# Kernel tuning notes

Hardware: AMD Instinct MI355X
Metric: run time of the kernel (lower is better)

The kernel has to match this reference:

```python
import math
import jax
import jax.numpy as jnp
from jax import lax

D_MODEL = 1024
BATCH = 16
SEQ = 256
DEPTH = 4
DEC_BATCH = 2
DEC_SEQ = 1024
PAST_LEN = 512

GRID_W = 64
CHUNK = 64
Q_BLOCK = 128
CONV_K = 5
ROPE_THETA = 10000.0
EPS = 1e-6
F32 = jnp.float32

GDN_HEADS = 4
GDN_DK = 64
GDN_DV = 64
SSD_HEADS = 4
SSD_P = 64
SSD_GROUPS = 2
SSD_N = 64
MLA_HEADS = 4
MLA_Q_LORA = 192
MLA_KV_LORA = 128
MLA_NOPE = 64
MLA_ROPE = 32
MLA_V = 64
GQA_HEADS = 4
GQA_KV_HEADS = 2
GQA_HD = 64
N_EXPERTS = 16
EXPERT_FF = 512
EC_FACTOR = 2

MIX_WIDTH = GDN_HEADS * GDN_DV + SSD_HEADS * SSD_P + MLA_HEADS * MLA_V + GQA_HEADS * GQA_HD
DEEPNORM_ALPHA = (2 * DEPTH) ** 0.25
DEEPNORM_BETA = (8 * DEPTH) ** -0.25

IN_SPLITS = (
    GDN_HEADS * GDN_DK, GDN_HEADS * GDN_DK, GDN_HEADS * GDN_DV, GDN_HEADS * GDN_DV,
    2 * GDN_HEADS, 2 * GDN_HEADS,
    SSD_HEADS * SSD_P, SSD_HEADS * SSD_P + 2 * SSD_GROUPS * SSD_N, 2 * SSD_HEADS,
    MLA_Q_LORA, MLA_KV_LORA, MLA_ROPE,
    GQA_HEADS * GQA_HD, GQA_KV_HEADS * GQA_HD, GQA_KV_HEADS * GQA_HD,
)
IN_WIDTH = sum(IN_SPLITS)


def _split(x, sizes):
    outs, start = [], 0
    for s in sizes:
        outs.append(x[..., start:start + s])
        start += s
    return outs


def rms_norm(x, g):
    x32 = x.astype(F32)
    y = x32 * lax.rsqrt(jnp.mean(x32 * x32, axis=-1, keepdims=True) + EPS)
    return (y * g.astype(F32)).astype(x.dtype)


def l2_norm(x):
    x32 = x.astype(F32)
    return x32 * lax.rsqrt(jnp.sum(x32 * x32, axis=-1, keepdims=True) + EPS)


def layer_norm(x, g, b):
    x32 = x.astype(F32)
    xc = x32 - jnp.mean(x32, axis=-1, keepdims=True)
    var = jnp.mean(xc * xc, axis=-1, keepdims=True)
    return (xc * lax.rsqrt(var + EPS) * g.astype(F32) + b.astype(F32)).astype(x.dtype)


def depthwise_conv(x, w):
    k = w.shape[0]
    return lax.conv_general_dilated(x, w[:, None, :], window_strides=(1,), padding=[(k // 2, k // 2)],
                                    dimension_numbers=('NWC', 'WIO', 'NWC'), feature_group_count=x.shape[-1])


def grid_positions(rows):
    return jnp.repeat(jnp.arange(rows), GRID_W), jnp.tile(jnp.arange(GRID_W), rows)


def apply_axial_rope(x, pos):
    row, col = pos
    half = x.shape[-1] // 2
    inv_freq = ROPE_THETA ** (-jnp.arange(0, half, 2, dtype=F32) / half)

    def rotate(xa, p):
        ang = p.astype(F32)[:, None] * inv_freq
        cos, sin = jnp.cos(ang)[:, None, :], jnp.sin(ang)[:, None, :]
        x1, x2 = jnp.split(xa.astype(F32), 2, axis=-1)
        return jnp.concatenate([x1 * cos - x2 * sin, x1 * sin + x2 * cos], axis=-1)

    return jnp.concatenate([rotate(x[..., :half], row), rotate(x[..., half:], col)], axis=-1).astype(x.dtype)


def block_attention(q, k, v, scale):
    bsz, tq = q.shape[:2]
    qb = jnp.swapaxes(q.reshape(bsz, tq // Q_BLOCK, Q_BLOCK, *q.shape[2:]), 0, 1)

    def one_block(qi):
        s = jnp.einsum('bqhrd,bkhd->bhrqk', qi, k).astype(F32) * scale
        prob = jax.nn.softmax(s, axis=-1).astype(v.dtype)
        return jnp.einsum('bhrqk,bkhd->bqhrd', prob, v)

    o = lax.map(one_block, qb)
    return jnp.swapaxes(o, 0, 1).reshape(bsz, tq, *o.shape[3:])


def delta_rule_chunked(q, k, v, beta, glog, s0):
    bsz, t, h, dk = q.shape
    n = t // CHUNK

    def chunks(a):
        a = a.astype(F32).reshape(bsz, n, CHUNK, h, -1)
        return jnp.transpose(a, (1, 0, 3, 2, 4))

    q, k, v = chunks(q) * dk ** -0.5, chunks(k), chunks(v)
    beta = chunks(beta[..., None])[..., 0]
    g = jnp.cumsum(chunks(glog[..., None])[..., 0], axis=-1)
    incl = jnp.tril(jnp.ones((CHUNK, CHUNK), bool))
    strict = jnp.tril(jnp.ones((CHUNK, CHUNK), bool), -1)
    diff = g[..., :, None] - g[..., None, :]
    decay = jnp.where(incl, jnp.exp(jnp.where(incl, diff, 0.0)), 0.0)
    lmat = jnp.where(strict, beta[..., :, None] * jnp.einsum('nbhck,nbhsk->nbhcs', k, k) * decay, 0.0)
    eye = jnp.eye(CHUNK, dtype=F32)
    tmat = lax.linalg.triangular_solve(eye + lmat, jnp.broadcast_to(eye, lmat.shape),
                                       left_side=True, lower=True, unit_diagonal=True)
    u = tmat @ (beta[..., None] * v)
    w = tmat @ (beta[..., None] * jnp.exp(g)[..., None] * k)
    qk = jnp.einsum('nbhck,nbhsk->nbhcs', q, k) * decay

    def step(s, inp):
        q_i, k_i, u_i, w_i, g_i, qk_i = inp
        v_new = u_i - w_i @ s
        o_i = (q_i * jnp.exp(g_i)[..., None]) @ s + qk_i @ v_new
        g_last = g_i[..., -1]
        k_dec = k_i * jnp.exp(g_last[..., None] - g_i)[..., None]
        s = s * jnp.exp(g_last)[..., None, None] + jnp.einsum('bhck,bhcv->bhkv', k_dec, v_new)
        return s, o_i

    s_final, o = lax.scan(step, s0.astype(F32), (q, k, u, w, g, qk))
    return jnp.transpose(o, (1, 0, 3, 2, 4)).reshape(bsz, t, h, -1), s_final


def ssd_chunked(x, a, bm, cm, h0):
    bsz, t, h, p = x.shape
    g_, n_ = bm.shape[2:]
    r = h // g_
    nc = t // CHUNK
    x = x.reshape(bsz, nc, CHUNK, g_, r, p)
    a_cum = jnp.cumsum(a.reshape(bsz, nc, CHUNK, g_, r), axis=2)
    bm = bm.reshape(bsz, nc, CHUNK, g_, n_)
    cm = cm.reshape(bsz, nc, CHUNK, g_, n_)
    incl = jnp.tril(jnp.ones((CHUNK, CHUNK), bool))[:, :, None, None]
    seg = a_cum[:, :, :, None] - a_cum[:, :, None, :]
    lmat = jnp.where(incl, jnp.exp(jnp.where(incl, seg, 0.0)), 0.0)
    cb = jnp.einsum('bclgn,bcsgn->bclsg', cm, bm)
    y_diag = jnp.einsum('bclsg,bclsgr,bcsgrp->bclgrp', cb, lmat, x)
    decay_to_end = jnp.exp(a_cum[:, :, -1:] - a_cum)
    chunk_states = jnp.einsum('bcsgn,bcsgr,bcsgrp->bcgrpn', bm, decay_to_end, x)
    chunk_decay = jnp.exp(a_cum[:, :, -1])

    def step(hs, inp):
        st, dec = inp
        return hs * dec[..., None, None] + st, hs

    h_final, h_enter = lax.scan(step, h0.astype(F32).reshape(bsz, g_, r, p, n_),
                                (jnp.moveaxis(chunk_states, 1, 0), jnp.moveaxis(chunk_decay, 1, 0)))
    h_enter = jnp.moveaxis(h_enter, 0, 1)
    y_off = jnp.einsum('bclgn,bcgrpn,bclgr->bclgrp', cm, h_enter, jnp.exp(a_cum))
    return (y_diag + y_off).reshape(bsz, t, h, p), h_final.reshape(bsz, h, p, n_)


def gated_deltanet(q, k, v, gate, b, a, conv_w, a_log, dt_bias, norm_w, s0):
    bsz, t, _ = q.shape
    qkv = jax.nn.silu(depthwise_conv(jnp.concatenate([q, k, v], axis=-1), conv_w))
    q, k, v = _split(qkv, (GDN_HEADS * GDN_DK, GDN_HEADS * GDN_DK, GDN_HEADS * GDN_DV))
    q = l2_norm(q.reshape(bsz, t, GDN_HEADS, GDN_DK))
    k = l2_norm(k.reshape(bsz, t, GDN_HEADS, GDN_DK))
    v = v.reshape(bsz, t, GDN_HEADS, GDN_DV)
    beta = jax.nn.sigmoid(b.astype(F32)).reshape(bsz, t, 2, GDN_HEADS)
    glog = -jnp.exp(a_log.astype(F32)) * jax.nn.softplus(
        a.astype(F32).reshape(bsz, t, 2, GDN_HEADS) + dt_bias.astype(F32))
    flip = lambda z: jnp.flip(z, axis=1)
    o_f, s_f = delta_rule_chunked(q, k, v, beta[:, :, 0], glog[:, :, 0], s0[:, 0])
    o_b, s_b = delta_rule_chunked(flip(q), flip(k), flip(v), flip(beta[:, :, 1]), flip(glog[:, :, 1]), s0[:, 1])
    o = rms_norm(o_f + flip(o_b), norm_w) * jax.nn.silu(gate.astype(F32).reshape(bsz, t, GDN_HEADS, GDN_DV))
    return o.reshape(bsz, t, GDN_HEADS * GDN_DV).astype(gate.dtype), jnp.stack([s_f, s_b], axis=1)


def mamba2_ssd(z, xbc, dt, conv_w, conv_b, a_log, dt_bias, d_skip, norm_w, h0):
    bsz, t, _ = z.shape
    xbc = jax.nn.silu(depthwise_conv(xbc, conv_w) + conv_b)
    x, bm, cm = _split(xbc, (SSD_HEADS * SSD_P, SSD_GROUPS * SSD_N, SSD_GROUPS * SSD_N))
    x = x.astype(F32).reshape(bsz, t, SSD_HEADS, SSD_P)
    bm = bm.astype(F32).reshape(bsz, t, SSD_GROUPS, SSD_N)
    cm = cm.astype(F32).reshape(bsz, t, SSD_GROUPS, SSD_N)
    dt = jax.nn.softplus(dt.astype(F32).reshape(bsz, t, 2, SSD_HEADS) + dt_bias.astype(F32))
    a = -jnp.exp(a_log.astype(F32))
    flip = lambda u: jnp.flip(u, axis=1)
    y_f, h_f = ssd_chunked(x * dt[:, :, 0, :, None], a[0] * dt[:, :, 0], bm, cm, h0[:, 0])
    y_b, h_b = ssd_chunked(flip(x * dt[:, :, 1, :, None]), flip(a[1] * dt[:, :, 1]), flip(bm), flip(cm), h0[:, 1])
    y = y_f + flip(y_b) + d_skip.astype(F32)[:, None] * x
    y = rms_norm(y * jax.nn.silu(z.astype(F32).reshape(bsz, t, SSD_HEADS, SSD_P)), norm_w)
    return y.reshape(bsz, t, SSD_HEADS * SSD_P).astype(z.dtype), jnp.stack([h_f, h_b], axis=1)


def mla_expand(ckv_n, krope, w_ukv):
    bsz, length, _ = ckv_n.shape
    kv = (ckv_n @ w_ukv).reshape(bsz, length, MLA_HEADS, MLA_NOPE + MLA_V)
    k_rope = jnp.broadcast_to(krope[:, :, None, :], (bsz, length, MLA_HEADS, MLA_ROPE)).astype(kv.dtype)
    return jnp.concatenate([kv[..., :MLA_NOPE], k_rope], axis=-1), kv[..., MLA_NOPE:]


def expert_choice_ffn(h, w_router, w_gate, w_up, w_down):
    bsz, t, _ = h.shape
    cap = EC_FACTOR * t // N_EXPERTS
    aff = jax.nn.softmax((h @ w_router).astype(F32), axis=-1)
    top_aff, top_idx = lax.top_k(jnp.swapaxes(aff, 1, 2), cap)
    xs = jax.vmap(lambda hb, ib: hb[ib])(h, top_idx)
    gt = jnp.einsum('becd,edf->becf', xs, w_gate)
    up = jnp.einsum('becd,edf->becf', xs, w_up)
    y = jnp.einsum('becf,efd->becd', jax.nn.silu(gt) * up, w_down) * top_aff[..., None].astype(h.dtype)
    b_idx = jnp.arange(bsz)[:, None, None]
# ... rest of the reference not shown
```

## Files before the change

kernel.hip:

```cpp
#include <hip/hip_runtime.h>
#include <hip/hip_bf16.h>
#include <hip/hip_cooperative_groups.h>
#include <cstdio>
namespace cg = cooperative_groups;

typedef __attribute__((ext_vector_type(8))) short bf16x8;
typedef __attribute__((ext_vector_type(4))) short bf16x4;
typedef __attribute__((ext_vector_type(4))) float f32x4;
typedef unsigned short u16;
typedef __attribute__((ext_vector_type(4))) unsigned int u32x4;

#define DEV __device__ __forceinline__

constexpr int NT = 6144;
constexpr int NKR = 7168;
constexpr int NP = 2688;
constexpr int NIN = 2680;
constexpr float EPSF = 1e-6f;
constexpr float ALPHA = 1.681792830507429f;

constexpr int C_GQ = 0, C_GK = 256, C_GV = 512, C_GG = 768, C_GB = 1024, C_GA = 1032, C_SZ = 1040, C_SX = 1296,
              C_SDT = 1808, C_CQ = 1816, C_CKV = 2008, C_KR = 2136, C_AQ = 2168, C_AK = 2424, C_AV = 2552;

constexpr size_t OUT_Y = 0, OUT_SGDN = 6291456, OUT_SSSD = 8388608, OUT_CKV = 10485760, OUT_KROPE = 12582912,
                 OUT_GK = 13107200, OUT_GV = 15204352;

constexpr size_t al256(size_t x) { return (x + 255) & ~size_t(255); }
constexpr size_t OFF_MODPART = 0;
constexpr size_t OFF_MOD = OFF_MODPART + al256(16ull * 4 * 3 * 6144 * 4);
constexpr size_t OFF_XCUR = OFF_MOD + al256(4ull * 3 * 6144 * 4);
constexpr size_t OFF_HMOD = OFF_XCUR + al256((size_t)NT * 1024 * 4);
constexpr size_t OFF_PROJ = OFF_HMOD + al256((size_t)NT * 1024 * 2);
constexpr size_t OFF_GQ = OFF_PROJ + al256((size_t)NT * NP * 4);
constexpr size_t OFF_GK = OFF_GQ + al256((size_t)NT * 256 * 4);
constexpr size_t OFF_GV = OFF_GK + al256((size_t)NT * 256 * 4);
constexpr size_t OFF_GBETA = OFF_GV + al256((size_t)NT * 256 * 4);
constexpr size_t OFF_GGLOG = OFF_GBETA + al256((size_t)NT * 8 * 4);
constexpr size_t OFF_SDT = OFF_GGLOG + al256((size_t)NT * 8 * 4);
constexpr size_t OFF_SA = OFF_SDT + al256((size_t)NT * 8 * 4);
constexpr size_t OFF_SX = OFF_SA + al256((size_t)NT * 8 * 4);
constexpr size_t OFF_AQ = OFF_SX + al256((size_t)NT * 512 * 4);
constexpr size_t OFF_AKV = OFF_AQ + al256((size_t)NT * 192 * 2);
constexpr size_t OFF_QCRAW = OFF_AKV + al256((size_t)NKR * 128 * 2);
constexpr size_t OFF_KMLA = OFF_QCRAW + al256((size_t)NT * 384 * 4);
constexpr size_t OFF_VTMLA = OFF_KMLA + al256((size_t)NKR * 4 * 96 * 2);
constexpr size_t OFF_QG = OFF_VTMLA + al256((size_t)4 * 64 * NKR * 2);
constexpr size_t OFF_KG = OFF_QG + al256((size_t)NT * 256 * 2);
constexpr size_t OFF_VTG = OFF_KG + al256((size_t)NKR * 128 * 2);
constexpr size_t OFF_GC = OFF_VTG + al256((size_t)2 * 64 * NKR * 2);
constexpr size_t OFF_QKBUF = OFF_GC + al256((size_t)2 * 8 * NT * 4);
constexpr size_t OFF_TBUF = OFF_QKBUF + al256((size_t)2 * 768 * 4096 * 4);
constexpr size_t OFF_OBUF = OFF_TBUF + al256((size_t)768 * 4096 * 4);
constexpr size_t OFF_YCAT = OFF_OBUF + al256((size_t)4 * NT * 256 * 4);
constexpr size_t OFF_MIX = OFF_YCAT + al256((size_t)NT * 1024 * 2);
constexpr size_t OFF_H2 = OFF_MIX + al256((size_t)NT * 1024 * 4);
constexpr size_t OFF_AFF = OFF_H2 + al256((size_t)NT * 1024 * 2);
constexpr size_t OFF_SELROW = OFF_AFF + al256((size_t)NT * 16 * 4);
constexpr size_t OFF_SELW = OFF_SELROW + al256((size_t)16 * 768 * 4);
constexpr size_t OFF_HBUF = OFF_SELW + al256((size_t)16 * 768 * 4);
constexpr size_t OFF_FFN = OFF_HBUF + al256((size_t)16 * 768 * 512 * 2);
constexpr size_t OFF_VGRM = OFF_FFN + al256((size_t)NT * 1024 * 4);
constexpr size_t OFF_WIN = OFF_VGRM + al256((size_t)NKR * 128 * 2);
constexpr size_t OFF_WOUT = OFF_WIN + al256((size_t)4 * NP * 1024 * 2);
constexpr size_t OFF_WUQ = OFF_WOUT + al256((size_t)4 * 1024 * 1024 * 2);
constexpr size_t OFF_WUKV = OFF_WUQ + al256((size_t)4 * 384 * 192 * 2);
constexpr size_t OFF_WGATE = OFF_WUKV + al256((size_t)4 * 512 * 128 * 2);
constexpr size_t OFF_WUP = OFF_WGATE + al256((size_t)64 * 512 * 1024 * 2);
constexpr size_t OFF_WDOWN = OFF_WUP + al256((size_t)64 * 512 * 1024 * 2);
constexpr size_t OFF_BAR = OFF_WDOWN + al256((size_t)64 * 1024 * 512 * 2);
constexpr size_t WS_TOTAL = OFF_BAR + al256(4096 * 4);

constexpr int SMEM_BYTES = 65536 + 1024;

struct P {
  const float* in[38];
  float* out;
  char* ws;
};
typedef const float* cfptr;
#define AS4 __attribute__((address_space(4)))
struct PX {
  const AS4 char* ka;
  char* ws;
  int tid, bid, nblk;
  DEV const float* in(int i) const { return *(const AS4 cfptr*)(ka + 8 * i); }
  DEV float* out() const { return (float*)*(const AS4 cfptr*)(ka + 304); }
};
DEV PX relaunder(const PX& q) {
  PX r;
  const AS4 char* k = (const AS4 char*)__builtin_amdgcn_kernarg_segment_ptr();
  asm volatile("" : "+s"(k));
  r.ka = k;
  r.ws = (char*)*(const AS4 cfptr*)(k + 312);
  int t = threadIdx.x, b = blockIdx.x, n = gridDim.x;
  asm volatile("" : "+v"(t));
  asm volatile("" : "+s"(b));
  asm volatile("" : "+s"(n));
  r.tid = t; r.bid = b; r.nblk = n;
  return r;
}
enum {
  I_XP = 0, I_XS, I_SGDN, I_SSSD, I_CKV, I_KROPE, I_CGK, I_CGV, I_C, I_CCTX, I_WADA, I_BADA, I_WIN, I_GCONV, I_GALOG,
  I_GDTB, I_GNORM, I_SCONVW, I_SCONVB, I_SALOG, I_SDTB, I_SD, I_SNORM, I_MQN, I_WUQ, I_MKVN, I_WUKV, I_GQN, I_GKN, I_WOUT,
  I_LN1G, I_LN1B, I_ROUTER, I_EGATE, I_EUP, I_EDOWN, I_LN2G, I_LN2B
};

typedef __attribute__((ext_vector_type(2))) float f32x2;
typedef __attribute__((ext_vector_type(2))) __bf16 bf16x2_t;
DEV unsigned pk_bf16(float a, float b) {
  f32x2 v = {a, b};
  bf16x2_t r = __builtin_convertvector(v, bf16x2_t);
  return *(unsigned*)&r;
}
DEV u16 f2bf(float f) { return (u16)(pk_bf16(f, 0.f) & 0xffffu); }
DEV float bf2f(u16 h) { return __uint_as_float(((unsigned)h) << 16); }
#define DPP_ADD(v, CTRL) ((v) + __int_as_float(__builtin_amdgcn_update_dpp(0, __float_as_int(v), (CTRL), 0xf, 0xf, true)))
DEV float row16_sum(float v) {
  v = DPP_ADD(v, 0xB1);
  v = DPP_ADD(v, 0x4E);
  v = DPP_ADD(v, 0x141);
  v = DPP_ADD(v, 0x140);
  return v;
}
// ... 337 lines not shown
  }
}

DEV void phase_inproj(const PX& p0, char* smem, int l) {
  const PX p = relaunder(p0);
  const u16* A = (const u16*)(p.ws + OFF_HMOD);
  const u16* W = (const u16*)(p.ws + OFF_WIN) + (size_t)l * NP * 1024;
  float* proj = (float*)(p.ws + OFF_PROJ);
  const int vx = p.bid & 7, lb = p.bid >> 3, nlb = p.nblk >> 3;
  for (int it = lb; it < 3 * 21; it += nlb) {
    const int nt_ = it % 21, mt_ = vx * 3 + it / 21;
    const int m0 = mt_ * 256, n0 = nt_ * 128;
    gemm_tile<8, 2>(p, smem, A, 1024, nullptr, m0, W + (size_t)n0 * 1024, nullptr, 1024, false,
              [=](auto& acc, int wm, int wn, int lane) {
#pragma unroll
                for (int mt = 0; mt < 8; ++mt)
#pragma unroll
                  for (int nt = 0; nt < 4; ++nt)
#pragma unroll
                    for (int j = 0; j < 4; ++j) {
                      int row = m0 + wm * 128 + mt * 16 + (lane >> 4) * 4 + j;
                      int col = n0 + wn * 64 + nt * 16 + (lane & 15);
                      proj[(size_t)row * NP + col] = acc[mt][nt][j];
                    }
              });
  }
}

DEV float rope_apply(float v, float pv, bool first, float pos, float invf) {
  float ang = pos * invf;
  float cs = cosf(ang), sn = sinf(ang);
  return first ? (v * cs - pv * sn) : (pv * sn + v * cs);
}

DEV void phase_post(const PX& p0, char* smem, int l) {
  const PX p = relaunder(p0);
  const int tid = p.tid, lane = tid & 63, wave = tid >> 6;
  const float* proj = (const float*)(p.ws + OFF_PROJ);
  float* gq = (float*)(p.ws + OFF_GQ);
  float* gk = (float*)(p.ws + OFF_GK);
  float* gv = (float*)(p.ws + OFF_GV);
  float* gbeta = (float*)(p.ws + OFF_GBETA);
  float* gglog = (float*)(p.ws + OFF_GGLOG);
  float* sdt = (float*)(p.ws + OFF_SDT);
  float* sa = (float*)(p.ws + OFF_SA);
  float* sx = (float*)(p.ws + OFF_SX);
  u16* Aq = (u16*)(p.ws + OFF_AQ);
  u16* Akv = (u16*)(p.ws + OFF_AKV);
  u16* Kmla = (u16*)(p.ws + OFF_KMLA);
  u16* Qg = (u16*)(p.ws + OFF_QG);
  u16* Kg = (u16*)(p.ws + OFF_KG);
  u16* Vrm = (u16*)(p.ws + OFF_VGRM);
  const float LOGTH = 9.210340371976184f;
  for (int job = p.bid * 4 + wave; job < NT + 1024; job += p.nblk * 4) {
    if (job < NT) {
      const int r = job;
      int seq, t, L, ci;
      row_info(r, seq, t, L, ci);
      const bool latent = r >= 4096;
      const int b = latent ? seq - 16 : seq;
      const int keyrow = latent ? (4096 + b * 1536 + 512 + t) : r;
      const float* pr = proj + (size_t)r * NP;
      float msk[5];
      int toff[5];
#pragma unroll
      for (int j = 0; j < 5; ++j) {
        const int tt = t + j - 2;
        const bool ok = (tt >= 0) && (tt < L);
        msk[j] = ok ? 1.f : 0.f;
        toff[j] = ok ? (j - 2) * NP : 0;
      }
      const float* gw = p.in(I_GCONV) + (size_t)l * 5 * 768;
#pragma unroll
      for (int q = 0; q < 12; ++q) {
        const int c = q * 64 + lane;
        float a = 0.f;
#pragma unroll
        for (int j = 0; j < 5; ++j) a += (gw[j * 768 + c] * msk[j]) * pr[toff[j] + c];
        float v = siluf(a);
        if (q < 8) {
          float ss = wave_sum(v * v);
          v *= rsqrtf(ss + EPSF);
        }
        float* dst = q < 4 ? gq : (q < 8 ? gk : gv);
        dst[(size_t)r * 256 + (q & 3) * 64 + lane] = v;
      }
      const float* sw = p.in(I_SCONVW) + (size_t)l * 5 * 512;
      const float* sb = p.in(I_SCONVB) + (size_t)l * 512;
#pragma unroll
      for (int q = 0; q < 8; ++q) {
        const int c = q * 64 + lane;
        float a = sb[c];
#pragma unroll
        for (int j = 0; j < 5; ++j) a += (sw[j * 512 + c] * msk[j]) * pr[toff[j] + C_SX + c];
        sx[(size_t)r * 512 + c] = siluf(a);
      }
      if (lane < 8) {
        gbeta[r * 8 + lane] = sigmoidf(pr[C_GB + lane]);
        gglog[r * 8 + lane] = -expf(p.in(I_GALOG)[l * 8 + lane]) * softplusf(pr[C_GA + lane] + p.in(I_GDTB)[l * 8 + lane]);
        float d = softplusf(pr[C_SDT + lane] + p.in(I_SDTB)[l * 8 + lane]);
        sdt[r * 8 + lane] = d;
        sa[r * 8 + lane] = -expf(p.in(I_SALOG)[l * 8 + lane]) * d;
      }
      {
        float q0 = pr[C_CQ + lane], q1 = pr[C_CQ + 64 + lane], q2 = pr[C_CQ + 128 + lane];
        float k0 = pr[C_CKV + lane], k1 = pr[C_CKV + 64 + lane];
        float sq = wave_sum(q0 * q0 + q1 * q1 + q2 * q2);
        float skv = wave_sum(k0 * k0 + k1 * k1);
        float rq = rsqrtf(sq * (1.f / 192.f) + EPSF), rkv = rsqrtf(skv * (1.f / 128.f) + EPSF);
        const float* qn = p.in(I_MQN) + l * 192;
        Aq[(size_t)r * 192 + lane] = f2bf(q0 * rq * qn[lane]);
        Aq[(size_t)r * 192 + 64 + lane] = f2bf(q1 * rq * qn[64 + lane]);
        Aq[(size_t)r * 192 + 128 + lane] = f2bf(q2 * rq * qn[128 + lane]);
        const float* kn = p.in(I_MKVN) + l * 128;
        float c0 = k0 * rkv * kn[lane], c1 = k1 * rkv * kn[64 + lane];
        Akv[(size_t)keyrow * 128 + lane] = f2bf(c0);
        Akv[(size_t)keyrow * 128 + 64 + lane] = f2bf(c1);
        if (!latent) {
          float* o = p.out() + OUT_CKV + ((size_t)(b * 4 + l) * 256 + t) * 128;
          o[lane] = c0;
          o[64 + lane] = c1;
        }
      }
      {
        float v = lane < 32 ? pr[C_KR + lane] : 0.f;
        if (!latent && lane < 32) p.out()[OUT_KROPE + ((size_t)(b * 4 + l) * 256 + t) * 32 + lane] = v;
        if (latent) {
          int within = lane & 15, i = within & 7;
          float pv = __shfl_xor(v, 8);
          float pos = (lane & 16) ? (float)(t & 63) : (float)(t >> 6);
          float invf = expf(-LOGTH * (float)(2 * i) / 16.f);
          v = rope_apply(v, pv, within < 8, pos, invf);
        }
        if (lane < 32) {
          u16 hv = f2bf(v);
#pragma unroll
          for (int h = 0; h < 4; ++h) Kmla[((size_t)keyrow * 4 + h) * 96 + 64 + lane] = hv;
        }
      }
      {
        const int within = lane & 31, i = within & 15;
        const float pos = (lane & 32) ? (float)(t & 63) : (float)(t >> 6);
        const float invf = expf(-LOGTH * (float)(2 * i) / 32.f);
        float cs = 1.f, sn = 0.f;
        if (latent) { float ang = pos * invf; cs = cosf(ang); sn = sinf(ang); }
        const float gqn = p.in(I_GQN)[l * 64 + lane], gkn = p.in(I_GKN)[l * 64 + lane];
#pragma unroll
        for (int h = 0; h < 4; ++h) {
          float v = pr[C_AQ + h * 64 + lane];
          float ms = wave_sum(v * v) * (1.f / 64.f);
          v = v * rsqrtf(ms + EPSF) * gqn;
          float pv = __shfl_xor(v, 16);
          if (latent) v = (within < 16) ? (v * cs - pv * sn) : (pv * sn + v * cs);
          Qg[(size_t)r * 256 + h * 64 + lane] = f2bf(v);
        }
#pragma unroll
        for (int h = 0; h < 2; ++h) {
          float v = pr[C_AK + h * 64 + lane];
          float ms = wave_sum(v * v) * (1.f / 64.f);
          v = v * rsqrtf(ms + EPSF) * gkn;
          if (!latent) p.out()[OUT_GK + ((size_t)(b * 4 + l) * 256 + t) * 128 + h * 64 + lane] = v;
          float pv = __shfl_xor(v, 16);
          if (latent) v = (within < 16) ? (v * cs - pv * sn) : (pv * sn + v * cs);
          Kg[(size_t)keyrow * 128 + h * 64 + lane] = f2bf(v);
          float vv = pr[C_AV + h * 64 + lane];
          if (!latent) p.out()[OUT_GV + ((size_t)(b * 4 + l) * 256 + t) * 128 + h * 64 + lane] = vv;
          Vrm[(size_t)keyrow * 128 + h * 64 + lane] = f2bf(vv);
        }
      }
    } else {
      const int q = job - NT;
      const int b = q >> 9, j = q & 511;
      const int keyrow = 4096 + b * 1536 + j;
      const size_t cb = ((size_t)(b * 4 + l) * 512 + j);
#pragma unroll
      for (int h = 0; h < 2; ++h) {
        int c = h * 64 + lane;
        Akv[(size_t)keyrow * 128 + c] = f2bf(p.in(I_CKV)[cb * 128 + c]);
        Kg[(size_t)keyrow * 128 + c] = f2bf(p.in(I_CGK)[cb * 128 + c]);
        Vrm[(size_t)keyrow * 128 + c] = f2bf(p.in(I_CGV)[cb * 128 + c]);
      }
      if (lane < 32) {
        u16 hv = f2bf(p.in(I_KROPE)[cb * 32 + lane]);
#pragma unroll
        for (int h = 0; h < 4; ++h) Kmla[((size_t)keyrow * 4 + h) * 96 + 64 + lane] = hv;
      }
    }
  }
}

template <int kind>
DEV void chunk_pre(const PX& p, char* smem, int item, int l) {
  int tid_l = p.tid;
  asm volatile("" : "+v"(tid_l));
  const int tid = tid_l, lane = tid & 63, wave = tid >> 6;
  const int g = lane >> 4, c = lane & 15;
  float* Qs = (float*)smem;
  float* Ks = Qs + 64 * 68;
  float* Ls = Ks + 64 * 68;
  float* gcs = Ls + 64 * 68;
  float* betas = gcs + 64;
  const int h = item & 3, dir = (item >> 2) & 1, cidx = item >> 3;
  int seq, n;
  if (cidx < 64) { seq = cidx >> 2; n = cidx & 3; } else { seq = 16 + ((cidx - 64) >> 4); n = (cidx - 64) & 15; }
  const int L = seq_len(seq), rb = seq_rowbase(seq);
  __syncthreads();
  {
    int i = tid >> 2, part = tid & 3;
    int pos = n * 64 + i;
    int t = dir ? (L - 1 - pos) : pos;
    int r = rb + t;
    const float *qsrc, *ksrc;
    if (kind == 0) {
      qsrc = (const float*)(p.ws + OFF_GQ) + (size_t)r * 256 + h * 64;
      ksrc = (const float*)(p.ws + OFF_GK) + (size_t)r * 256 + h * 64;
    } else {
      const float* sxr = (const float*)(p.ws + OFF_SX) + (size_t)r * 512;
      qsrc = sxr + 384 + (h >> 1) * 64;
      ksrc = sxr + 256 + (h >> 1) * 64;
    }
#pragma unroll
    for (int u = 0; u < 4; ++u) {
      *(float4*)&Qs[i * 68 + part * 16 + u * 4] = *(const float4*)&qsrc[part * 16 + u * 4];
      *(float4*)&Ks[i * 68 + part * 16 + u * 4] = *(const float4*)&ksrc[part * 16 + u * 4];
    }
  }
  float* GC = (float*)(p.ws + OFF_GC) + (size_t)(kind * 8 + dir * 4 + h) * NT;
  if (wave == 0) {
    int pos = n * 64 + lane;
    int t = dir ? (L - 1 - pos) : pos;
    int r = rb + t;
    float gl = (kind == 0) ? ((const float*)(p.ws + OFF_GGLOG))[r * 8 + dir * 4 + h] : ((const float*)(p.ws + OFF_SA))[r * 8 + dir * 4 + h];
    float v = gl;
#pragma unroll
    for (int o = 1; o < 64; o <<= 1) {
      float u = __shfl_up(v, o);
      if (lane >= o) v += u;
    }
    gcs[lane] = v;
    GC[r] = v;
    betas[lane] = (kind == 0) ? ((const float*)(p.ws + OFF_GBETA))[r * 8 + dir * 4 + h] : 0.f;
  }
  __syncthreads();
  const float scale = (kind == 0) ? 0.125f : 1.f;
  float* QKb = (float*)(p.ws + OFF_QKBUF) + ((size_t)kind * 768 + item) * 4096;
#pragma unroll
  for (int nt = 0; nt < 4; ++nt) {
    f32x4 a1 = {0, 0, 0, 0}, a2 = {0, 0, 0, 0};
    if (nt <= wave) {
#pragma unroll
      for (int ks = 0; ks < 16; ++ks) {
        float qa = Qs[(wave * 16 + c) * 68 + ks * 4 + g];
        float ka = Ks[(wave * 16 + c) * 68 + ks * 4 + g];
        float kb = Ks[(nt * 16 + c) * 68 + ks * 4 + g];
        a1 = __builtin_amdgcn_mfma_f32_16x16x4f32(qa, kb, a1, 0, 0, 0);
        if (kind == 0) a2 = __builtin_amdgcn_mfma_f32_16x16x4f32(ka, kb, a2, 0, 0, 0);
      }
    }
#pragma unroll
    for (int j = 0; j < 4; ++j) {
      int row = wave * 16 + g * 4 + j, col = nt * 16 + c;
      float dec = (col <= row) ? expf(gcs[row] - gcs[col]) : 0.f;
      QKb[row * 64 + col] = (col <= row) ? a1[j] * scale * dec : 0.f;
      if (kind == 0) Ls[row * 68 + col] = (col < row) ? betas[row] * a2[j] * dec : 0.f;
    }
  }
  if (kind == 0) {
    __syncthreads();
    if (wave == 0) {
      float* Tb = (float*)(p.ws + OFF_TBUF) + (size_t)item * 4096;
      float t[64];
#pragma unroll
      for (int cc = 0; cc < 64; ++cc) {
        float a = (cc == lane) ? 1.f : 0.f;
#pragma unroll
        for (int s = 0; s < cc; ++s) a -= Ls[cc * 68 + s] * t[s];
        t[cc] = a;
        Tb[cc * 64 + lane] = a;
        __builtin_amdgcn_sched_barrier(0);
      }
    }
  }
}

template <int kind>
DEV void chunk_scan(const PX& p, char* smem, int seq, int dir, int h, int dvq, int l) {
  int tid_l = p.tid;
  asm volatile("" : "+v"(tid_l));
  const int tid = tid_l, lane = tid & 63, wave = tid >> 6;
  const int g = lane >> 4, c = lane & 15;
  float* Sl = (float*)smem;
  float* Rb = Sl + 1024;
  float* Vn = Rb + 1024;
  float* gcs = Vn + 1024;
  float* betas = gcs + 64;
  float* egs = betas + 64;
  float* decs = egs + 64;
  float* Kl = decs + 64;
  const int L = seq_len(seq), rb = seq_rowbase(seq), nch = L >> 6;
  const bool latent = seq >= 16;
  const int b = latent ? seq - 16 : seq;
  const int dv0 = dvq * 16;
  const float scale = (kind == 0) ? 0.125f : 1.f;
  f32x4 S;
#pragma unroll
  for (int j = 0; j < 4; ++j) {
    int dk = wave * 16 + g * 4 + j;
    float v = 0.f;
    if (latent) {
      size_t base = ((size_t)((b * 4 + l) * 2 + dir) * 4 + h) * 4096;
      v = (kind == 0) ? p.in(I_SGDN)[base + dk * 64 + dv0 + c] : p.in(I_SSSD)[base + (size_t)(dv0 + c) * 64 + dk];
    }
    S[j] = v;
  }
  __syncthreads();
// ... 195 lines not shown
  constexpr int NKC = (64 * (DQK / 8)) / 256;
  u32x4 kreg[NKC], vreg[2];
  int klds[NKC], vlds[2];
  const u16* kgp[NKC];
  const u16* vgp[2];
#pragma unroll
  for (int i = 0; i < NKC; ++i) {
    int id = tid + 256 * i;
    int row = id / (DQK / 8), ch = id % (DQK / 8);
    klds[i] = row * KSTR + ch * 8;
    kgp[i] = Kgl + (size_t)row * kstride + ch * 8;
    kreg[i] = *(const u32x4*)kgp[i];
  }
#pragma unroll
  for (int i = 0; i < 2; ++i) {
    int id = tid + 256 * i;
    int row = id >> 3, ch = id & 7;
    vlds[i] = row * 72 + ch * 8;
    vgp[i] = Vgl + (size_t)row * NKR + ch * 8;
    vreg[i] = *(const u32x4*)vgp[i];
  }
  for (int kt0 = 0; kt0 < Lk; kt0 += 64) {
    __syncthreads();
#pragma unroll
    for (int i = 0; i < NKC; ++i) *(u32x4*)&Ks[klds[i]] = kreg[i];
#pragma unroll
    for (int i = 0; i < 2; ++i) *(u32x4*)&Vs[vlds[i]] = vreg[i];
    __syncthreads();
    {
      const int kn = (kt0 + 64 < Lk) ? kt0 + 64 : kt0;
#pragma unroll
      for (int i = 0; i < NKC; ++i) kreg[i] = *(const u32x4*)(kgp[i] + (size_t)kn * kstride);
#pragma unroll
      for (int i = 0; i < 2; ++i) vreg[i] = *(const u32x4*)(vgp[i] + kn);
    }
    f32x4 s[4];
#pragma unroll
    for (int kt = 0; kt < 4; ++kt) {
      s[kt] = f32x4{0, 0, 0, 0};
#pragma unroll
      for (int ks = 0; ks < NKS; ++ks) {
        bf16x8 kfr = *(const bf16x8*)&Ks[(kt * 16 + c) * KSTR + ks * 32 + g * 8];
        s[kt] = __builtin_amdgcn_mfma_f32_16x16x32_bf16(kfr, qf[ks], s[kt], 0, 0, 0);
      }
    }
    float mx = -1e30f;
#pragma unroll
    for (int kt = 0; kt < 4; ++kt)
#pragma unroll
      for (int j = 0; j < 4; ++j) mx = fmaxf(mx, s[kt][j]);
    mx = fmaxf(mx, __shfl_xor(mx, 16));
    mx = fmaxf(mx, __shfl_xor(mx, 32));
    float mnew = fmaxf(m, mx);
    float alpha = exp2f(m - mnew);
    m = mnew;
    float ls = 0.f;
#pragma unroll
    for (int kt = 0; kt < 4; ++kt)
#pragma unroll
      for (int j = 0; j < 4; ++j) {
        float e = exp2f(s[kt][j] - mnew);
        s[kt][j] = e;
        ls += e;
      }
    lsum = lsum * alpha + ls;
#pragma unroll
    for (int d = 0; d < 4; ++d)
#pragma unroll
      for (int j = 0; j < 4; ++j) o[d][j] *= alpha;
#pragma unroll
    for (int kk = 0; kk < 2; ++kk) {
      u32x4 pfu;
      pfu[0] = pk_bf16(s[2 * kk][0], s[2 * kk][1]);
      pfu[1] = pk_bf16(s[2 * kk][2], s[2 * kk][3]);
      pfu[2] = pk_bf16(s[2 * kk + 1][0], s[2 * kk + 1][1]);
      pfu[3] = pk_bf16(s[2 * kk + 1][2], s[2 * kk + 1][3]);
      bf16x8 pf = *(bf16x8*)&pfu;
#pragma unroll
      for (int d = 0; d < 4; ++d) {
        bf16x4 lo = *(const bf16x4*)&Vs[(d * 16 + c) * 72 + kk * 32 + g * 4];
        bf16x4 hi = *(const bf16x4*)&Vs[(d * 16 + c) * 72 + kk * 32 + 16 + g * 4];
        bf16x8 vf;
        vf[0] = lo[0]; vf[1] = lo[1]; vf[2] = lo[2]; vf[3] = lo[3];
        vf[4] = hi[0]; vf[5] = hi[1]; vf[6] = hi[2]; vf[7] = hi[3];
        o[d] = __builtin_amdgcn_mfma_f32_16x16x32_bf16(vf, pf, o[d], 0, 0, 0);
      }
    }
  }
  lsum += __shfl_xor(lsum, 16);
  lsum += __shfl_xor(lsum, 32);
  const float inv = 1.f / lsum;
  u16* yc = (u16*)(p.ws + OFF_YCAT) + (size_t)r * 1024 + (MLA ? 512 : 768) + head * 64;
#pragma unroll
  for (int d = 0; d < 4; ++d) {
    bf16x4 v;
#pragma unroll
    for (int j = 0; j < 4; ++j) v[j] = (short)f2bf(o[d][j] * inv);
    *(bf16x4*)&yc[d * 16 + g * 4] = v;
  }
}

DEV void phase_p2b(const PX& p0, char* smem, int l) {
  const PX p = relaunder(p0);
  unsigned* ctr = (unsigned*)(p.ws + OFF_BAR) + 3616 + l;
  volatile int* s_item = (volatile int*)(smem + SMEM_BYTES - 16);
  for (;;) {
    __syncthreads();
    if (p.tid == 0) *s_item = (int)xb_add(ctr, 1u);
    __syncthreads();
    const int it = *s_item;
    if (it >= 768 + 768 + 224 + 144 + 224) break;
    if (it >= 768 + 768 + 224 + 144) {
      const int id = it - (768 + 768 + 224 + 144);
      const int kt = id >> 1, kvh = id & 1;
      u16* Tl = (u16*)smem;
      const u16* Vrm = (const u16*)(p.ws + OFF_VGRM);
      u16* VTg = (u16*)(p.ws + OFF_VTG);
      const int tid = p.tid;
#pragma unroll
      for (int i = 0; i < 2; ++i) {
        int cid = tid + 256 * i;
        int key = cid >> 3, ch = cid & 7;
        *(u32x4*)&Tl[key * 72 + ch * 8] = *(const u32x4*)&Vrm[(size_t)(kt * 64 + key) * 128 + kvh * 64 + ch * 8];
      }
      __syncthreads();
#pragma unroll
      for (int i = 0; i < 2; ++i) {
        int cid = tid + 256 * i;
        int dv = cid >> 3, k8 = cid & 7;
        u32x4 o;
#pragma unroll
        for (int e = 0; e < 4; ++e) {
          unsigned lo = Tl[(k8 * 8 + 2 * e) * 72 + dv], hi = Tl[(k8 * 8 + 2 * e + 1) * 72 + dv];
          o[e] = lo | (hi << 16);
        }
        *(u32x4*)&VTg[(size_t)(kvh * 64 + dv) * NKR + kt * 64 + k8 * 8] = o;
      }
      continue;
    }
    if (it < 768) {
      chunk_pre<0>(p, smem, it, l);
    } else if (it < 1536) {
      chunk_pre<1>(p, smem, it - 768, l);
    } else if (it < 1536 + 224) {
      int id = it - 1536;
      const int m0 = (id >> 2) * 128, n0 = (id & 3) * 128;
      const u16* W = (const u16*)(p.ws + OFF_WUKV) + (size_t)l * 512 * 128;
      u16* Kmla = (u16*)(p.ws + OFF_KMLA);
      u16* VT = (u16*)(p.ws + OFF_VTMLA);
      gemm_tile<4, 4>(p, smem, (const u16*)(p.ws + OFF_AKV), 128, nullptr, m0, W + (size_t)n0 * 128, nullptr, 128, false,
                [=](auto& acc, int wm, int wn, int lane) {
                  const int hh = n0 >> 7;
                  u16* Tv = (u16*)smem;
                  if (wn == 0) {
#pragma unroll
                    for (int mt = 0; mt < 4; ++mt)
#pragma unroll
                      for (int nt = 0; nt < 4; ++nt)
#pragma unroll
                        for (int j = 0; j < 4; ++j) {
                          int keyrow = m0 + wm * 64 + mt * 16 + (lane >> 4) * 4 + j;
                          int w = nt * 16 + (lane & 15);
                          Kmla[((size_t)keyrow * 4 + hh) * 96 + w] = f2bf(acc[mt][nt][j]);
                        }
                  } else {
#pragma unroll
                    for (int mt = 0; mt < 4; ++mt)
#pragma unroll
                      for (int nt = 0; nt < 4; ++nt) {
                        int keyl = wm * 64 + mt * 16 + (lane >> 4) * 4;
                        int dv = nt * 16 + (lane & 15);
                        uint2 v;
                        v.x = pk_bf16(acc[mt][nt][0], acc[mt][nt][1]);
                        v.y = pk_bf16(acc[mt][nt][2], acc[mt][nt][3]);
                        *(uint2*)&Tv[dv * 136 + keyl] = v;
                      }
                  }
                  __syncthreads();
                  {
                    const int tid = p.tid;
#pragma unroll
                    for (int i = 0; i < 4; ++i) {
                      int cid = tid + 256 * i;
                      int dv = cid >> 4, ch = cid & 15;
                      *(u32x4*)&VT[(size_t)(hh * 64 + dv) * NKR + m0 + ch * 8] = *(const u32x4*)&Tv[dv * 136 + ch * 8];
                    }
                  }
                });
    } else {
      int id = it - 1536 - 224;
      const int m0 = (id / 3) * 128, n0 = (id % 3) * 128;
      const u16* W = (const u16*)(p.ws + OFF_WUQ) + (size_t)l * 384 * 192;
      float* qc = (float*)(p.ws + OFF_QCRAW);
      gemm_tile<4, 2>(p, smem, (const u16*)(p.ws + OFF_AQ), 192, nullptr, m0, W + (size_t)n0 * 192, nullptr, 192, false,
                [=](auto& acc, int wm, int wn, int lane) {
#pragma unroll
                  for (int mt = 0; mt < 4; ++mt)
#pragma unroll
                    for (int nt = 0; nt < 4; ++nt)
#pragma unroll
                      for (int j = 0; j < 4; ++j) {
                        int row = m0 + wm * 64 + mt * 16 + (lane >> 4) * 4 + j;
                        int col = n0 + wn * 64 + nt * 16 + (lane & 15);
                        qc[(size_t)row * 384 + col] = acc[mt][nt][j];
                      }
                });
    }
  }
}

DEV void phase_p2c(const PX& p0, char* smem, int l) {
  const PX p = relaunder(p0);
  unsigned* ctr = (unsigned*)(p.ws + OFF_BAR) + 3600 + l;
  volatile int* s_item = (volatile int*)(smem + SMEM_BYTES - 16);
  for (;;) {
    __syncthreads();
    if (p.tid == 0) *s_item = (int)xb_add(ctr, 1u);
    __syncthreads();
    const int it = *s_item;
    if (it >= 1920) break;
    int id = it;
    if (id < 128) { attn_item<96, true>(p, smem, 16 + (id >> 6), (id >> 4) & 3, id & 15); continue; }
    id -= 128;
    if (id < 128) { attn_item<64, false>(p, smem, 16 + (id >> 6), (id >> 4) & 3, id & 15); continue; }
    id -= 128;
    if (id < 64) { chunk_scan<0>(p, smem, 16 + (id >> 5), (id >> 4) & 1, (id >> 2) & 3, id & 3, l); continue; }
    id -= 64;
    if (id < 64) { chunk_scan<1>(p, smem, 16 + (id >> 5), (id >> 4) & 1, (id >> 2) & 3, id & 3, l); continue; }
    id -= 64;
    if (id < 256) { attn_item<96, true>(p, smem, id >> 4, (id >> 2) & 3, id & 3); continue; }
    id -= 256;
    if (id < 256) { attn_item<64, false>(p, smem, id >> 4, (id >> 2) & 3, id & 3); continue; }
    id -= 256;
    if (id < 512) { chunk_scan<0>(p, smem, id >> 5, (id >> 4) & 1, (id >> 2) & 3, id & 3, l); continue; }
    id -= 512;
    chunk_scan<1>(p, smem, id >> 5, (id >> 4) & 1, (id >> 2) & 3, id & 3, l);
  }
}

DEV void phase_combine(const PX& p0, int l) {
  const PX p = relaunder(p0);
  const int tid = p.tid, lane = tid & 63, wave = tid >> 6;
  const float* Ob = (const float*)(p.ws + OFF_OBUF);
  const float* proj = (const float*)(p.ws + OFF_PROJ);
  const float* sx = (const float*)(p.ws + OFF_SX);
  u16* yc = (u16*)(p.ws + OFF_YCAT);
  const float gnw = p.in(I_GNORM)[l * 64 + lane], snw = p.in(I_SNORM)[l * 64 + lane];
  for (int r = p.bid * 4 + wave; r < NT; r += p.nblk * 4) {
    const float* pr = proj + (size_t)r * NP;
#pragma unroll
    for (int h = 0; h < 4; ++h) {
      const int c = h * 64 + lane;
      float o = Ob[((size_t)0 * NT + r) * 256 + c] + Ob[((size_t)1 * NT + r) * 256 + c];
      float ms = wave_sum(o * o) * (1.f / 64.f);
      float y = o * rsqrtf(ms + EPSF) * gnw * siluf(pr[C_GG + c]);
      yc[(size_t)r * 1024 + c] = f2bf(y);
      float y2 = Ob[((size_t)2 * NT + r) * 256 + c] + Ob[((size_t)3 * NT + r) * 256 + c] + p.in(I_SD)[l * 4 + h] * sx[(size_t)r * 512 + c];
      y2 *= siluf(pr[C_SZ + c]);
      float ms2 = wave_sum(y2 * y2) * (1.f / 64.f);
      yc[(size_t)r * 1024 + 256 + c] = f2bf(y2 * rsqrtf(ms2 + EPSF) * snw);
    }
  }
}

DEV void phase_outproj(const PX& p0, char* smem, int l) {
  const PX p = relaunder(p0);
  const u16* A = (const u16*)(p.ws + OFF_YCAT);
  const u16* W = (const u16*)(p.ws + OFF_WOUT) + (size_t)l * 1024 * 1024;
  float* mix = (float*)(p.ws + OFF_MIX);
  const int vx = p.bid & 7, lb = p.bid >> 3, nlb = p.nblk >> 3;
  for (int it = lb; it < 6 * 8; it += nlb) {
    const int m0 = (vx * 6 + (it >> 3)) * 128, n0 = (it & 7) * 128;
// ... 275 lines not shown
    GSYNC(); \
    phase_topk(p, smem); \
    GSYNC(); \
    phase_gateup(p, smem, l); \
    GSYNC(); \
    phase_down(p, smem, l); \
    GSYNC(); \
    phase_ln2(p, l); \
    GSYNC();
__global__ void __launch_bounds__(256, 2) mega(P pk) {
  cg::grid_group grid = cg::this_grid();
  __shared__ __attribute__((aligned(16))) char smem[SMEM_BYTES];
  __shared__ uint4 xb_words;
  if (threadIdx.x == 0) xb_words = make_uint4(0u, 0u, 0u, 0u);
  __syncthreads();
  unsigned* const bar = (unsigned*)(pk.ws + OFF_BAR);
  if (threadIdx.x == 0) (void)xb_add(&bar[XB_XCNT(xb_xcc_id())], 1u);
  if (pk.ws == nullptr) grid.sync();
#define GSYNC() xcd_barrier((unsigned*)(pk.ws + OFF_BAR), (volatile LAS unsigned*)&xb_words)
  PX p;
  p.ka = (const AS4 char*)__builtin_amdgcn_kernarg_segment_ptr();
  p.ws = pk.ws;
  p.tid = threadIdx.x; p.bid = blockIdx.x; p.nblk = gridDim.x;
  phase0(p, smem);
  phase_convert(p, smem);
  GSYNC();
  phase0b(p);
  GSYNC();
  phase0c(p);
  GSYNC();
  LAYER_BODY(0)
  LAYER_BODY(1)
  LAYER_BODY(2)
  LAYER_BODY(3)
}

extern "C" void kernel_launch(void* const* d_in, const int* in_sizes, int n_in, void* d_out, int out_size, void* d_ws,
                              size_t ws_size, hipStream_t stream) {
  static int grid_blocks = 0;
  if (!grid_blocks) {
    int dev = 0, cus = 0, per_cu = 0;
    hipGetDevice(&dev);
    hipDeviceGetAttribute(&cus, hipDeviceAttributeMultiprocessorCount, dev);
    hipOccupancyMaxActiveBlocksPerMultiprocessor(&per_cu, (const void*)mega, 256, 0);
    if (per_cu < 1) per_cu = 1;
    if (per_cu > 2) per_cu = 2;
    grid_blocks = (cus * per_cu) & ~7;
  }
  if (ws_size < WS_TOTAL) { fprintf(stderr, "workspace too small: %zu < %zu\n", ws_size, (size_t)WS_TOTAL); return; }
  P p{};
  for (int i = 0; i < 38; ++i) p.in[i] = (const float*)d_in[i];
  p.out = (float*)d_out;
  p.ws = (char*)d_ws;
  hipMemsetAsync((char*)d_ws + OFF_BAR, 0, 4096 * 4, stream);
  void* args[] = {&p};
  hipError_t e = hipLaunchCooperativeKernel((const void*)mega, dim3(grid_blocks), dim3(256), args, 0, stream);
  if (e != hipSuccess) fprintf(stderr, "cooperative launch failed: %s (grid %d)\n", hipGetErrorString(e), grid_blocks);
}
```

Baseline: 2.330 ms.

## Shard work-queue counters, pair rows in conv prep, use fast exp intrinsics

The dynamic work queues in two attention/scan phases now use eight sharded atomic counters, each on its own cache line, selected by block index modulo eight. Each block takes its first item statically and atomics only hand out later items, which reduces contention on a single global counter. The short-conv prep loop handles two adjacent rows per wave so each loaded weight and input tap feeds both outputs. Exact exp and exp2 calls in the chunk decay and softmax paths become hardware intrinsics, trading a little accuracy for cheaper transcendentals.

```diff
diff --git a/kernel.hip b/kernel.hip
--- a/kernel.hip
+++ b/kernel.hip
@@ -68,7 +68,7 @@
 constexpr size_t OFF_WUP = OFF_WGATE + al256((size_t)64 * 512 * 1024 * 2);
 constexpr size_t OFF_WDOWN = OFF_WUP + al256((size_t)64 * 512 * 1024 * 2);
 constexpr size_t OFF_BAR = OFF_WDOWN + al256((size_t)64 * 1024 * 512 * 2);
-constexpr size_t WS_TOTAL = OFF_BAR + al256(4096 * 4);
+constexpr size_t WS_TOTAL = OFF_BAR + al256(8192 * 4);
 
 constexpr int SMEM_BYTES = 65536 + 1024;
 
@@ -512,20 +512,19 @@
   u16* Kg = (u16*)(p.ws + OFF_KG);
   u16* Vrm = (u16*)(p.ws + OFF_VGRM);
   const float LOGTH = 9.210340371976184f;
-  for (int job = p.bid * 4 + wave; job < NT + 1024; job += p.nblk * 4) {
-    if (job < NT) {
-      const int r = job;
-      int seq, t, L, ci;
-      row_info(r, seq, t, L, ci);
-      const bool latent = r >= 4096;
+  for (int job = p.bid * 4 + wave; job < NT / 2 + 1024; job += p.nblk * 4) {
+    if (job < NT / 2) {
+      const int r0 = job * 2;
+      int seq, t0, L, ci;
+      row_info(r0, seq, t0, L, ci);
+      const bool latent = r0 >= 4096;
       const int b = latent ? seq - 16 : seq;
-      const int keyrow = latent ? (4096 + b * 1536 + 512 + t) : r;
-      const float* pr = proj + (size_t)r * NP;
-      float msk[5];
-      int toff[5];
-#pragma unroll
-      for (int j = 0; j < 5; ++j) {
-        const int tt = t + j - 2;
+      const float* pr0 = proj + (size_t)r0 * NP;
+      float msk[6];
+      int toff[6];
+#pragma unroll
+      for (int j = 0; j < 6; ++j) {
+        const int tt = t0 + j - 2;
         const bool ok = (tt >= 0) && (tt < L);
         msk[j] = ok ? 1.f : 0.f;
         toff[j] = ok ? (j - 2) * NP : 0;
@@ -534,27 +533,48 @@
 #pragma unroll
       for (int q = 0; q < 12; ++q) {
         const int c = q * 64 + lane;
-        float a = 0.f;
-#pragma unroll
-        for (int j = 0; j < 5; ++j) a += (gw[j * 768 + c] * msk[j]) * pr[toff[j] + c];
-        float v = siluf(a);
+        float x[6];
+#pragma unroll
+        for (int j = 0; j < 6; ++j) x[j] = pr0[toff[j] + c] * msk[j];
+        float a0 = 0.f, a1 = 0.f;
+#pragma unroll
+        for (int j = 0; j < 5; ++j) {
+          const float w = gw[j * 768 + c];
+          a0 += w * x[j];
+          a1 += w * x[j + 1];
+        }
+        float v0 = siluf(a0), v1 = siluf(a1);
         if (q < 8) {
-          float ss = wave_sum(v * v);
-          v *= rsqrtf(ss + EPSF);
+          v0 *= rsqrtf(wave_sum(v0 * v0) + EPSF);
+          v1 *= rsqrtf(wave_sum(v1 * v1) + EPSF);
         }
         float* dst = q < 4 ? gq : (q < 8 ? gk : gv);
-        dst[(size_t)r * 256 + (q & 3) * 64 + lane] = v;
+        dst[(size_t)r0 * 256 + (q & 3) * 64 + lane] = v0;
+        dst[(size_t)(r0 + 1) * 256 + (q & 3) * 64 + lane] = v1;
       }
       const float* sw = p.in(I_SCONVW) + (size_t)l * 5 * 512;
       const float* sb = p.in(I_SCONVB) + (size_t)l * 512;
 #pragma unroll
       for (int q = 0; q < 8; ++q) {
         const int c = q * 64 + lane;
-        float a = sb[c];
-#pragma unroll
-        for (int j = 0; j < 5; ++j) a += (sw[j * 512 + c] * msk[j]) * pr[toff[j] + C_SX + c];
-        sx[(size_t)r * 512 + c] = siluf(a);
-      }
+        float x[6];
+#pragma unroll
+        for (int j = 0; j < 6; ++j) x[j] = pr0[toff[j] + C_SX + c] * msk[j];
+        float a0 = sb[c], a1 = a0;
+#pragma unroll
+        for (int j = 0; j < 5; ++j) {
+          const float w = sw[j * 512 + c];
+          a0 += w * x[j];
+          a1 += w * x[j + 1];
+        }
+        sx[(size_t)r0 * 512 + c] = siluf(a0);
+        sx[(size_t)(r0 + 1) * 512 + c] = siluf(a1);
+      }
+#pragma unroll 1
+      for (int rr = 0; rr < 2; ++rr) {
+      const int r = r0 + rr, t = t0 + rr;
+      const int keyrow = latent ? (4096 + b * 1536 + 512 + t) : r;
+      const float* pr = pr0 + (size_t)rr * NP;
       if (lane < 8) {
         gbeta[r * 8 + lane] = sigmoidf(pr[C_GB + lane]);
         gglog[r * 8 + lane] = -expf(p.in(I_GALOG)[l * 8 + lane]) * softplusf(pr[C_GA + lane] + p.in(I_GDTB)[l * 8 + lane]);
@@ -628,8 +648,9 @@
           Vrm[(size_t)keyrow * 128 + h * 64 + lane] = f2bf(vv);
         }
       }
+      }
     } else {
-      const int q = job - NT;
+      const int q = job - NT / 2;
       const int b = q >> 9, j = q & 511;
       const int keyrow = 4096 + b * 1536 + j;
       const size_t cb = ((size_t)(b * 4 + l) * 512 + j);
@@ -720,7 +741,7 @@
 #pragma unroll
     for (int j = 0; j < 4; ++j) {
       int row = wave * 16 + g * 4 + j, col = nt * 16 + c;
-      float dec = (col <= row) ? expf(gcs[row] - gcs[col]) : 0.f;
+      float dec = (col <= row) ? __expf(gcs[row] - gcs[col]) : 0.f;
       QKb[row * 64 + col] = (col <= row) ? a1[j] * scale * dec : 0.f;
       if (kind == 0) Ls[row * 68 + col] = (col < row) ? betas[row] * a2[j] * dec : 0.f;
     }
@@ -1022,14 +1043,14 @@
     mx = fmaxf(mx, __shfl_xor(mx, 16));
     mx = fmaxf(mx, __shfl_xor(mx, 32));
     float mnew = fmaxf(m, mx);
-    float alpha = exp2f(m - mnew);
+    float alpha = __builtin_amdgcn_exp2f(m - mnew);
     m = mnew;
     float ls = 0.f;
 #pragma unroll
     for (int kt = 0; kt < 4; ++kt)
 #pragma unroll
       for (int j = 0; j < 4; ++j) {
-        float e = exp2f(s[kt][j] - mnew);
+        float e = __builtin_amdgcn_exp2f(s[kt][j] - mnew);
         s[kt][j] = e;
         ls += e;
       }
@@ -1072,13 +1093,16 @@
 
 DEV void phase_p2b(const PX& p0, char* smem, int l) {
   const PX p = relaunder(p0);
-  unsigned* ctr = (unsigned*)(p.ws + OFF_BAR) + 3616 + l;
+  const int shard = p.bid & 7, lb0 = p.bid >> 3, nlb0 = p.nblk >> 3;
+  unsigned* ctr = (unsigned*)(p.ws + OFF_BAR) + 4096 + ((4 + l) * 8 + shard) * 16;
   volatile int* s_item = (volatile int*)(smem + SMEM_BYTES - 16);
+  bool first = true;
   for (;;) {
     __syncthreads();
-    if (p.tid == 0) *s_item = (int)xb_add(ctr, 1u);
+    if (p.tid == 0) *s_item = first ? lb0 : (nlb0 + (int)xb_add(ctr, 1u));
+    first = false;
     __syncthreads();
-    const int it = *s_item;
+    const int it = *s_item * 8 + shard;
     if (it >= 768 + 768 + 224 + 144 + 224) break;
     if (it >= 768 + 768 + 224 + 144) {
       const int id = it - (768 + 768 + 224 + 144);
@@ -1181,13 +1205,16 @@
 
 DEV void phase_p2c(const PX& p0, char* smem, int l) {
   const PX p = relaunder(p0);
-  unsigned* ctr = (unsigned*)(p.ws + OFF_BAR) + 3600 + l;
+  const int shard = p.bid & 7, lb0 = p.bid >> 3, nlb0 = p.nblk >> 3;
+  unsigned* ctr = (unsigned*)(p.ws + OFF_BAR) + 4096 + (l * 8 + shard) * 16;
   volatile int* s_item = (volatile int*)(smem + SMEM_BYTES - 16);
+  bool first = true;
   for (;;) {
     __syncthreads();
-    if (p.tid == 0) *s_item = (int)xb_add(ctr, 1u);
+    if (p.tid == 0) *s_item = first ? lb0 : (nlb0 + (int)xb_add(ctr, 1u));
+    first = false;
     __syncthreads();
-    const int it = *s_item;
+    const int it = *s_item * 8 + shard;
     if (it >= 1920) break;
     int id = it;
     if (id < 128) { attn_item<96, true>(p, smem, 16 + (id >> 6), (id >> 4) & 3, id & 15); continue; }
@@ -1569,7 +1596,7 @@
   for (int i = 0; i < 38; ++i) p.in[i] = (const float*)d_in[i];
   p.out = (float*)d_out;
   p.ws = (char*)d_ws;
-  hipMemsetAsync((char*)d_ws + OFF_BAR, 0, 4096 * 4, stream);
+  hipMemsetAsync((char*)d_ws + OFF_BAR, 0, 8192 * 4, stream);
   void* args[] = {&p};
   hipError_t e = hipLaunchCooperativeKernel((const void*)mega, dim3(grid_blocks), dim3(256), args, 0, stream);
   if (e != hipSuccess) fprintf(stderr, "cooperative launch failed: %s (grid %d)\n", hipGetErrorString(e), grid_blocks);
```

New measurement: 2.283 ms. 1.02x faster.
